# Optimization experiments

Measured on AMD Instinct MI355X. Metric: run time of the kernel, lower is better.

Reference implementation:

```python
"""Hybrid interleaved decoder trunk: DEPTH residual layers alternating between
(A) a short gated depthwise-convolution mixer (LFM2 style) and
(B) forgetting attention (FoX style, data-dependent cumulative log-forget bias,
    QK-norm, no other positional encoding).
Each layer is one pre-RMSNorm mixer sub-layer whose single combined input
projection also yields a SiLU output-gate path (Mamba-block widening), followed by
one output projection added to the residual stream.

Inputs:
  x               (BATCH, SEQ, D_MODEL) float32
  conv_norm_g     (N_CONV, D_MODEL)
  conv_w_in       (N_CONV, D_MODEL, 4*D_MODEL)   columns = [B | C | x | gate]
  conv_w          (N_CONV, CONV_WIDTH, D_MODEL)  depthwise causal conv taps
  conv_w_out      (N_CONV, D_MODEL, D_MODEL)
  attn_norm_g     (N_ATTN, D_MODEL)
  attn_w_in       (N_ATTN, D_MODEL, 4*D_MODEL + N_HEADS) columns = [q | k | v | gate | forget]
  attn_b_f        (N_ATTN, N_HEADS)
  attn_q_norm_g   (N_ATTN, HEAD_DIM)
  attn_k_norm_g   (N_ATTN, HEAD_DIM)
  attn_w_out      (N_ATTN, D_MODEL, D_MODEL)
Output: (BATCH, SEQ, D_MODEL)
"""
import math
import jax, jax.numpy as jnp
from jax import lax

D_MODEL = 1024
BATCH = 1
SEQ = 16384
DEPTH = 2

N_MIXERS = 2
N_CONV = (DEPTH + 1) // 2
N_ATTN = DEPTH // 2
CONV_WIDTH = 3
HEAD_DIM = 64
N_HEADS = D_MODEL // HEAD_DIM
Q_BLOCK = 128
RMS_EPS = 1e-6


def _rmsnorm(x, g):
    xf = x.astype(jnp.float32)
    inv = lax.rsqrt(jnp.mean(xf * xf, axis=-1, keepdims=True) + RMS_EPS)
    return (xf * inv * g.astype(jnp.float32)).astype(x.dtype)


def _short_conv_layer(x, norm_g, w_in, conv_w, w_out):
    h = _rmsnorm(x, norm_g)
    proj = jnp.einsum('bsd,de->bse', h, w_in)
    b_g, c_g, xin, z = jnp.split(proj, 4, axis=-1)
    u = c_g * xin
    y = lax.conv_general_dilated(
        u, conv_w[:, None, :].astype(u.dtype),
        window_strides=(1,), padding=[(CONV_WIDTH - 1, 0)],
        dimension_numbers=('NWC', 'WIO', 'NWC'),
        feature_group_count=D_MODEL)
    y = b_g * y * jax.nn.silu(z)
    return x + jnp.einsum('bse,ed->bsd', y, w_out)


def _forgetting_attention(q, k, v, log_f):
    S = q.shape[2]
    c = jnp.cumsum(log_f, axis=-1)
    scale = 1.0 / math.sqrt(HEAD_DIM)
    kpos = jnp.arange(S)
    neg = jnp.finfo(jnp.float32).min

    def block(i):
        start = i * Q_BLOCK
        qb = lax.dynamic_slice_in_dim(q, start, Q_BLOCK, axis=2)
        cb = lax.dynamic_slice_in_dim(c, start, Q_BLOCK, axis=2)
        s = jnp.einsum('bhqd,bhkd->bhqk', qb, k) * scale
        s = s + cb[..., :, None] - c[..., None, :]
        qpos = start + jnp.arange(Q_BLOCK)
        s = jnp.where(kpos[None, :] <= qpos[:, None], s, neg)
        p = jax.nn.softmax(s, axis=-1)
        return jnp.einsum('bhqk,bhkd->bhqd', p, v)

    out = lax.map(block, jnp.arange(S // Q_BLOCK))
    nb, b, h, qn, dh = out.shape
    return jnp.transpose(out, (1, 2, 0, 3, 4)).reshape(b, h, nb * qn, dh)


def _attn_layer(x, norm_g, w_in, b_f, q_g, k_g, w_out):
    B, S, D = x.shape
    h = _rmsnorm(x, norm_g)
    proj = jnp.einsum('bsd,de->bse', h, w_in)
    q = proj[..., 0 * D:1 * D]
    k = proj[..., 1 * D:2 * D]
    v = proj[..., 2 * D:3 * D]
    z = proj[..., 3 * D:4 * D]
    f_logit = proj[..., 4 * D:].astype(jnp.float32) + b_f.astype(jnp.float32)
    to_heads = lambda t: jnp.transpose(t.reshape(B, S, N_HEADS, HEAD_DIM), (0, 2, 1, 3))
    q = _rmsnorm(to_heads(q), q_g).astype(jnp.float32)
    k = _rmsnorm(to_heads(k), k_g).astype(jnp.float32)
    v = to_heads(v).astype(jnp.float32)
    log_f = jnp.transpose(jax.nn.log_sigmoid(f_logit), (0, 2, 1))
    o = _forgetting_attention(q, k, v, log_f)
    o = jnp.transpose(o, (0, 2, 1, 3)).reshape(B, S, D).astype(x.dtype)
    o = o * jax.nn.silu(z)
    return x + jnp.einsum('bse,ed->bsd', o, w_out)


def setup_inputs(seed: int = 0) -> dict:
    key = jax.random.key(seed)
    ks = jax.random.split(key, 12)
    D = D_MODEL
    s_d = D ** -0.5
    x = jax.random.normal(ks[0], (BATCH, SEQ, D), jnp.float32)
    conv_norm_g = 1.0 + 0.02 * jax.random.normal(ks[1], (N_CONV, D), jnp.float32)
    conv_w_in = jax.random.normal(ks[2], (N_CONV, D, 4 * D), jnp.float32) * s_d
    conv_w = jax.random.normal(ks[3], (N_CONV, CONV_WIDTH, D), jnp.float32) * (CONV_WIDTH ** -0.5)
    conv_w_out = jax.random.normal(ks[4], (N_CONV, D, D), jnp.float32) * s_d
    attn_norm_g = 1.0 + 0.02 * jax.random.normal(ks[5], (N_ATTN, D), jnp.float32)
    attn_w_in = jax.random.normal(ks[6], (N_ATTN, D, 4 * D + N_HEADS), jnp.float32) * s_d
    attn_b_f = jax.random.uniform(ks[7], (N_ATTN, N_HEADS), jnp.float32, 1.0, 4.0)
    attn_q_norm_g = 1.0 + 0.02 * jax.random.normal(ks[8], (N_ATTN, HEAD_DIM), jnp.float32)
    attn_k_norm_g = 1.0 + 0.02 * jax.random.normal(ks[9], (N_ATTN, HEAD_DIM), jnp.float32)
    attn_w_out = jax.random.normal(ks[10], (N_ATTN, D, D), jnp.float32) * s_d
    return {"x": x, "conv_norm_g": conv_norm_g, "conv_w_in": conv_w_in, "conv_w": conv_w,
            "conv_w_out": conv_w_out, "attn_norm_g": attn_norm_g, "attn_w_in": attn_w_in,
            "attn_b_f": attn_b_f, "attn_q_norm_g": attn_q_norm_g, "attn_k_norm_g": attn_k_norm_g,
            "attn_w_out": attn_w_out}


def reference(x, conv_norm_g, conv_w_in, conv_w, conv_w_out, attn_norm_g, attn_w_in,
              attn_b_f, attn_q_norm_g, attn_k_norm_g, attn_w_out):
    for i in range(DEPTH):
        j = i // N_MIXERS
        if i % N_MIXERS == 0:
            x = _short_conv_layer(x, conv_norm_g[j], conv_w_in[j], conv_w[j], conv_w_out[j])
        else:
            x = _attn_layer(x, attn_norm_g[j], attn_w_in[j], attn_b_f[j],
                            attn_q_norm_g[j], attn_k_norm_g[j], attn_w_out[j])
    return x
```

## Files before the change

### kernel.hip

```cpp
#include <hip/hip_runtime.h>
#include <hip/hip_cooperative_groups.h>
#include <cstdio>
#include <cstdint>
namespace cg = cooperative_groups;
namespace pg8 {
#define PG8_LAS __attribute__((address_space(3)))
typedef unsigned short bf16_t;
typedef short bf16x8 __attribute__((ext_vector_type(8)));
typedef float f32x4 __attribute__((ext_vector_type(4)));
typedef unsigned u32x4 __attribute__((ext_vector_type(4)));
constexpr int BM = 256, BK = 64, HALF = 128, HTB = HALF * BK * 2  , STAGE_BYTES = 8 * HTB, NXCD = 8, WGM = 8;

__host__ __device__ __forceinline__ int lds_byte(int r, int c) { const int st = (r >> 4) * 2 + (c >> 5), rr = r & 15, cc = c & 31, ob = rr * 64 + cc * 2; return st * 1024 + (ob ^ (((ob >> 9) & 1) << 5)); }
__host__ __device__ __forceinline__ void stage_rc(int b, int& R, int& C) { const int st = b / 1024, sb = b % 1024, swz = sb ^ (((sb >> 9) & 1) << 5); R = (st >> 1) * 16 + swz / 64; C = (st & 1) * 32 + (swz % 64) / 2; }
__host__ __device__ __forceinline__ int perm32(int rho) { const int n = rho >> 4, i = rho & 15; return 8 * (i >> 2) + 4 * n + (i & 3); }

struct Unit { int pm, pn; };
struct Gemm { const bf16_t* A; const bf16_t* Bt; int M, N, K; };

struct StaticOrder {
    int nM, nN, nwg, G, c;
    __host__ __device__ void init(int M, int N, int G_, int c_) { nM = M / BM; nN = N / BM; nwg = nM * nN; G = G_; c = c_; }
    __host__ __device__ bool next(int i, Unit& u) const {
        const long L = (long)i * G + c; if (L >= nwg) return false;
// ... 69 lines not shown
};
struct EpiAttnIn {
    static constexpr bool PERM = true, AFTER_DRAIN = false;
    bf16_t* Q; bf16_t* K; bf16_t* V; bf16_t* SZ; const float* SSQ; const float* gq; const float* gk; float qscale;
    __device__ __forceinline__ void operator()(const f32x4 (&acc)[2][2][4][2], const Unit& u, int wr, int wc, int fr, int fq) const {
        const int kind = u.pn >> 2, hb = (u.pn & 3) * 4 + wc, row0 = u.pm * BM + wr * 64 + fr, col0 = hb * 64 + 8 * fq;
        bf16_t* base = kind == 0 ? Q : kind == 1 ? K : kind == 2 ? V : SZ;
        const float* g = kind == 0 ? gq : gk; const float post = kind == 0 ? qscale : 1.0f;
        f32x4 gv[2][2];
#pragma unroll
        for (int bj = 0; bj < 2; ++bj)
#pragma unroll
            for (int n = 0; n < 2; ++n) gv[bj][n] = *(const f32x4*)(g + 32 * bj + 8 * fq + 4 * n);
        float rsv[2][4];
#pragma unroll
        for (int ai = 0; ai < 2; ++ai)
#pragma unroll
            for (int m = 0; m < 4; ++m) { const f32x4 sa = *((const f32x4*)(SSQ + (size_t)(row0 + ai * HALF + m * 16) * 16) + fq); rsv[ai][m] = (sa[0] + sa[1]) + (sa[2] + sa[3]); }
#pragma unroll
        for (int ai = 0; ai < 2; ++ai)
#pragma unroll
            for (int m = 0; m < 4; ++m) { float ss = rsv[ai][m]; ss += __shfl_xor(ss, 16); ss += __shfl_xor(ss, 32); rsv[ai][m] = __builtin_amdgcn_rsqf(ss * (1.0f / 1024.0f) + 1e-6f); }
#pragma unroll
        for (int ai = 0; ai < 2; ++ai)
#pragma unroll
            for (int m = 0; m < 4; ++m) { const int row = row0 + ai * HALF + m * 16;
                const float rs = rsv[ai][m];
                f32x4 v[2][2];
#pragma unroll
                for (int bj = 0; bj < 2; ++bj)
#pragma unroll
                    for (int n = 0; n < 2; ++n) v[bj][n] = acc[ai][bj][m][n] * rs;
                if (kind < 2) { float hs = 0.f;
#pragma unroll
                    for (int bj = 0; bj < 2; ++bj)
#pragma unroll
                        for (int n = 0; n < 2; ++n) { const f32x4 x = v[bj][n]; hs += (x[0] * x[0] + x[1] * x[1]) + (x[2] * x[2] + x[3] * x[3]); }
                    hs += __shfl_xor(hs, 16); hs += __shfl_xor(hs, 32);
                    const float r = __builtin_amdgcn_rsqf(hs * (1.0f / 64.0f) + 1e-6f) * post;
#pragma unroll
                    for (int bj = 0; bj < 2; ++bj)
#pragma unroll
                        for (int n = 0; n < 2; ++n) v[bj][n] = v[bj][n] * r * gv[bj][n];
                } else if (kind == 3) {
#pragma unroll
                    for (int bj = 0; bj < 2; ++bj)
#pragma unroll
                        for (int n = 0; n < 2; ++n)
#pragma unroll
                            for (int e = 0; e < 4; ++e) v[bj][n][e] = v[bj][n][e] * sigmoid_f(v[bj][n][e]);
                }
#pragma unroll
                for (int bj = 0; bj < 2; ++bj) { u32x4 w; w.x = cvt_pk_bf16(v[bj][0][0], v[bj][0][1]); w.y = cvt_pk_bf16(v[bj][0][2], v[bj][0][3]); w.z = cvt_pk_bf16(v[bj][1][0], v[bj][1][1]); w.w = cvt_pk_bf16(v[bj][1][2], v[bj][1][3]);
                    *(u32x4*)(base + (size_t)row * 1024 + col0 + 32 * bj) = w; } }
    }
};
struct EpiOut {
    static constexpr bool PERM = true, AFTER_DRAIN = false;
    const bf16_t* X1B; float* OUT;
    __device__ __forceinline__ void operator()(const f32x4 (&acc)[2][2][4][2], const Unit& u, int wr, int wc, int fr, int fq) const {
        const int row0 = u.pm * BM + wr * 64 + fr, col0 = u.pn * BM + wc * 32 + 8 * fq;
#pragma unroll
        for (int ai = 0; ai < 2; ++ai)
#pragma unroll
            for (int m = 0; m < 4; ++m)
#pragma unroll
                for (int bj = 0; bj < 2; ++bj) { const size_t off = (size_t)(row0 + ai * HALF + m * 16) * 1024 + col0 + bj * HALF; const u32x4 w = *(const u32x4*)(X1B + off);
                    const f32x4 b0 = {__uint_as_float(w.x << 16), __uint_as_float(w.x & 0xffff0000u), __uint_as_float(w.y << 16), __uint_as_float(w.y & 0xffff0000u)};
                    const f32x4 b1 = {__uint_as_float(w.z << 16), __uint_as_float(w.z & 0xffff0000u), __uint_as_float(w.w << 16), __uint_as_float(w.w & 0xffff0000u)};
                    __builtin_nontemporal_store(b0 + acc[ai][bj][m][0], (f32x4*)(OUT + off)); __builtin_nontemporal_store(b1 + acc[ai][bj][m][1], (f32x4*)(OUT + off + 4)); }
    }
};

template <class Epi, class Sched, bool ALIGN_EPI = false, bool SP2 = false>
__device__ __forceinline__ void gemm_phase(PG8_LAS unsigned char* lds, const Gemm g, const Sched& S, const Epi& E) {
    int tid_ = threadIdx.x; asm volatile("" : "+v"(tid_));
    const int tid = tid_, wid = __builtin_amdgcn_readfirstlane(tid >> 6), lane = tid & 63, wr = wid >> 2, wc = wid & 3, fr = lane & 15, fq = lane >> 4;
    const int K = g.K, nt = K / BK;
    unsigned voffA[2], voffB[2];
#pragma unroll
    for (int i = 0; i < 2; ++i) { int R, C; stage_rc(tid * 16 + i * 8192, R, C); const int Rb = Epi::PERM ? ((R & ~31) + perm32(R & 31)) : R;
        voffA[i] = (unsigned)(R * K + C) * 2u; voffB[i] = (unsigned)(Rb * K + C) * 2u; }
    const size_t kstep = (size_t)(BK * 2);
    const size_t hstep = (size_t)HALF * K * 2;
    const size_t tstep = 2 * hstep;
    const unsigned ldsw = (unsigned)wid * 1024u;
    const int aoff = lds_byte(wr * 64 + fr, fq * 8), boff = lds_byte(wc * 32 + fr, fq * 8);
#define PG8_SA(b, h) (((b) * 2 + (h)) * HTB)
#define PG8_SB(b, h) ((4 + (b) * 2 + (h)) * HTB)
#define PG8_STAGE(bufoff, gbase, voff) do { _Pragma("unroll") for (int _i = 0; _i < 2; ++_i) \
        __builtin_amdgcn_global_load_lds((const unsigned*)((const char*)(gbase) + (voff)[_i]), (PG8_LAS unsigned*)(lds + (bufoff) + ldsw + _i * 8192), 16, 0, 0); } while (0)
#define PG8_LDA(dst, b, h) do { _Pragma("unroll") for (int m = 0; m < 4; ++m) _Pragma("unroll") for (int k = 0; k < 2; ++k) dst[m][k] = *(const PG8_LAS bf16x8*)(lds + PG8_SA(b, h) + aoff + m * 2048 + k * 1024); } while (0)
#define PG8_LDB(dst, b, h) do { _Pragma("unroll") for (int n = 0; n < 2; ++n) _Pragma("unroll") for (int k = 0; k < 2; ++k) dst[n][k] = *(const PG8_LAS bf16x8*)(lds + PG8_SB(b, h) + boff + n * 2048 + k * 1024); } while (0)
#define PG8_MMA(ai, bj, At, Bt) do { __builtin_amdgcn_s_setprio(1); _Pragma("unroll") for (int m = 0; m < 4; ++m) _Pragma("unroll") for (int n = 0; n < 2; ++n) _Pragma("unroll") for (int k = 0; k < 2; ++k) \
        acc[ai][bj][m][n] = __builtin_amdgcn_mfma_f32_16x16x32_bf16(Bt[n][k], At[m][k], acc[ai][bj][m][n], 0, 0, 0); __builtin_amdgcn_s_setprio(0); } while (0)
#define PG8_WAIT_V(n) asm volatile("s_waitcnt vmcnt(" #n ")" ::: "memory")
#define PG8_WAIT_L(n) asm volatile("s_waitcnt lgkmcnt(" #n ")" ::: "memory")
#define PG8_BAR __builtin_amdgcn_s_barrier()
#define PG8_SCHED __builtin_amdgcn_sched_barrier(0)
    Unit cur, nxt; int ui = 0;
    if (!S.next(0, cur)) return;
    f32x4 acc[2][2][4][2];
#pragma unroll
    for (int a = 0; a < 2; ++a)
#pragma unroll
        for (int b = 0; b < 2; ++b)
#pragma unroll
// ... 138 lines not shown
  float a=max3f(p0[0],p0[1],p1[0]),b=max3f(p0[2],p0[3],p1[1]);a=max3f(a,p1[2],p1[3]);
  #pragma unroll
  for(int r=4;r<16;r+=4){a=max3f(a,p0[r],p0[r+1]);b=max3f(b,p0[r+2],p0[r+3]);a=max3f(a,p1[r],p1[r+1]);b=max3f(b,p1[r+2],p1[r+3]);}
  const float m=max2f(a,b);
  auto rr=__builtin_amdgcn_permlane32_swap(__float_as_uint(m),__float_as_uint(m),false,false);
  return max2f(__uint_as_float(rr[0]),__uint_as_float(rr[1]));
}
__device__ __forceinline__ void pv(f32x16*o,int vb,bf16x8 pa0,bf16x8 pa1,bf16x8 pa2,bf16x8 pa3){
  #pragma unroll
  for(int d0=0;d0<2;++d0){s16x4 lo[4],hi[4];
    #pragma unroll
    for(int ks=0;ks<4;++ks){
      asm volatile("ds_read_b64_tr_b16 %0,%1 offset:%c2":"=&v"(lo[ks]):"v"(vb),"i"(d0*4096+ks*1024):"memory");
      asm volatile("ds_read_b64_tr_b16 %0,%1 offset:%c2":"=&v"(hi[ks]):"v"(vb),"i"(d0*4096+ks*1024+512):"memory");}
    asm volatile("s_waitcnt lgkmcnt(0)":::"memory");SBAR();
    #define PK(k) (bf16x8){lo[k][0],lo[k][1],lo[k][2],lo[k][3],hi[k][0],hi[k][1],hi[k][2],hi[k][3]}
    o[d0]=__builtin_amdgcn_mfma_f32_32x32x16_bf16(pa0,PK(0),o[d0],0,0,0);
    o[d0]=__builtin_amdgcn_mfma_f32_32x32x16_bf16(pa1,PK(1),o[d0],0,0,0);
    o[d0]=__builtin_amdgcn_mfma_f32_32x32x16_bf16(pa2,PK(2),o[d0],0,0,0);
    o[d0]=__builtin_amdgcn_mfma_f32_32x32x16_bf16(pa3,PK(3),o[d0],0,0,0);
    #undef PK
  }
}

#ifndef ATTN_STORE16
#define ATTN_STORE16(p,v) (*(u32x4*)(p)=(v))
#endif
typedef float f32x4v __attribute__((ext_vector_type(4)));
__device__ __forceinline__ void attn_tables(int h,int qb,const float*__restrict__ TOT,float negTH,int ui,char*shm,int lane){
  typedef __attribute__((address_space(3))) float lds_f; typedef __attribute__((address_space(3))) int lds_i;
  const lds_cptr shmL=(lds_cptr)shm; lds_f* rtab=(lds_f*)(shmL+LDS_RT)+ui*256; lds_i* tsw=(lds_i*)(shmL+LDS_RT+8192);
  const int j0=4*qb; const float* tp=TOT+h*(SEQ/KVBLK); const int base=j0-1-4*lane;
  const float v0=base>=0?tp[base>=0?base:0]:0.f, v1=base-1>=0?tp[base-1>=0?base-1:0]:0.f, v2=base-2>=0?tp[base-2>=0?base-2:0]:0.f, v3=base-3>=0?tp[base-3>=0?base-3:0]:0.f;
  const float s0=v0,s1=s0+v1,s2=s1+v2,s3=s2+v3; float inc=s3;
  _Pragma("unroll") for(int o=1;o<64;o<<=1){const float y=__shfl_up(inc,o); if(lane>=o)inc+=y;}
  const float off=inc-s3; const float S0=off+s0,S1=off+s1,S2=off+s2,S3=off+s3;
  int cnt=((base>=0&&(S0-v0)>=negTH)?1:0)+((base-1>=0&&(S1-v1)>=negTH)?1:0)+((base-2>=0&&(S2-v2)>=negTH)?1:0)+((base-3>=0&&(S3-v3)>=negTH)?1:0);
  _Pragma("unroll") for(int o=1;o<64;o<<=1)cnt+=__shfl_xor(cnt,o);
  if(base>=0)rtab[base]=-S0; if(base-1>=0)rtab[base-1]=-S1; if(base-2>=0)rtab[base-2]=-S2; if(base-3>=0)rtab[base-3]=-S3;
  if(lane==0){const float a=tp[j0],b2=tp[j0+1],c=tp[j0+2]; rtab[j0]=0.f; rtab[j0+1]=a; rtab[j0+2]=a+b2; rtab[j0+3]=a+b2+c; tsw[ui]=(j0-cnt)&~1;}
}
__device__ __forceinline__ void attn_tables_fin(int qb,float v0,float v1,float v2,float v3,float a,float b2,float c,float negTH,int ui,char*shm,int lane){
  typedef __attribute__((address_space(3))) float lds_f; typedef __attribute__((address_space(3))) int lds_i;
  const lds_cptr shmL=(lds_cptr)shm; lds_f* rtab=(lds_f*)(shmL+LDS_RT)+ui*256; lds_i* tsw=(lds_i*)(shmL+LDS_RT+8192);
  const int j0=4*qb; const int base=j0-1-4*lane;
  const float s0=v0,s1=s0+v1,s2=s1+v2,s3=s2+v3; float inc=s3;
  _Pragma("unroll") for(int o=1;o<64;o<<=1){const float y=__shfl_up(inc,o); if(lane>=o)inc+=y;}
  const float off=inc-s3; const float S0=off+s0,S1=off+s1,S2=off+s2,S3=off+s3;
  int cnt=((base>=0&&(S0-v0)>=negTH)?1:0)+((base-1>=0&&(S1-v1)>=negTH)?1:0)+((base-2>=0&&(S2-v2)>=negTH)?1:0)+((base-3>=0&&(S3-v3)>=negTH)?1:0);
  _Pragma("unroll") for(int o=1;o<64;o<<=1)cnt+=__shfl_xor(cnt,o);
  if(base>=0)rtab[base]=-S0; if(base-1>=0)rtab[base-1]=-S1; if(base-2>=0)rtab[base-2]=-S2; if(base-3>=0)rtab[base-3]=-S3;
  if(lane==0){ rtab[j0]=0.f; rtab[j0+1]=a; rtab[j0+2]=a+b2; rtab[j0+3]=a+b2+c; tsw[ui]=(j0-cnt)&~1;}
}
__device__ __forceinline__ int q_unit(int q,unsigned n){ return 8*(8*(int)(n>>3)+q)+(int)(n&7u); }
__device__ __forceinline__ int q_take(unsigned*ctr,int x,unsigned n){
  if(n<(unsigned)(NUNITS/8)) return q_unit(x,n);
  for(int t=1;t<8;++t){ const int q=(x+t)&7; const unsigned m=__hip_atomic_fetch_add(ctr+64*q,1u,__ATOMIC_RELAXED,__HIP_MEMORY_SCOPE_AGENT); if(m<(unsigned)(NUNITS/8)) return q_unit(q,m); }
  return NUNITS; }
__device__ __forceinline__ float bflo(unsigned w){return __uint_as_float(w<<16);} __device__ __forceinline__ float bfhi(unsigned w){return __uint_as_float(w&0xffff0000u);}
template<int THRL> __device__ __forceinline__ void attn_unit(int h,int qb,const bf16*Q,const bf16*__restrict__ K,const bf16*__restrict__ V,const bf16*__restrict__ SZ,bf16*O,const float*__restrict__ CL,int ui,unsigned*ctr,int xq,const float*__restrict__ TOT,float negTH,const __attribute__((address_space(3))) int*hor,char*shm){
  int tid_=threadIdx.x; asm volatile("":"+v"(tid_)); const int tid=tid_,lane=tid&63,r32=lane&31,hi=lane>>5; const int wid=__builtin_amdgcn_readfirstlane(tid>>6);
  const int q0=qb*QB;
  typedef __attribute__((address_space(3))) float lds_f; typedef __attribute__((address_space(3))) int lds_i;
  const lds_cptr shmL=(lds_cptr)shm;
  lds_f* c2l=(lds_f*)(shmL+LDS_C2); const lds_f* rtab=(const lds_f*)(shmL+LDS_RT)+ui*256; const lds_i* tsw=(const lds_i*)(shmL+LDS_RT+8192);
  const int ts=__builtin_amdgcn_readfirstlane(tsw[ui]);
  const lds_cptr c2p=shmL+LDS_C2+hi*16;
  const long rowbase=0;
  const bf16*Qw=Q+(long)(q0+wid*QBLK)*DM+h*D;
  const bf16*Kh=K+(long)ts*KVBLK*DM+h*D,*Vh=V+(long)ts*KVBLK*DM+h*D;
  #define INITLD(P0,P1,t) do{ const __attribute__((address_space(3))) f32x4v* cp_=(const __attribute__((address_space(3))) f32x4v*)(c2p+(t)*256); \
    _Pragma("unroll") for(int g_=0;g_<4;++g_){ const f32x4v a_=cp_[2*g_], b_=cp_[8+2*g_]; \
      P0[4*g_]=a_[0];P0[4*g_+1]=a_[1];P0[4*g_+2]=a_[2];P0[4*g_+3]=a_[3]; P1[4*g_]=b_[0];P1[4*g_+1]=b_[1];P1[4*g_+2]=b_[2];P1[4*g_+3]=b_[3]; } }while(0)
  #define INITSUB(P0,P1) do{ const float nm_=-mhat; _Pragma("unroll") for(int r=0;r<16;++r){P0[r]=nm_-P0[r];P1[r]=nm_-P1[r];} }while(0)
  #define CBIAS(P0,P1,t) do{ const __attribute__((address_space(3))) f32x4v* cp_=(const __attribute__((address_space(3))) f32x4v*)(c2p+(t)*256); \
    _Pragma("unroll") for(int g_=0;g_<4;++g_){ const f32x4v a_=cp_[2*g_], b_=cp_[8+2*g_]; \
      P0[4*g_]-=a_[0];P0[4*g_+1]-=a_[1];P0[4*g_+2]-=a_[2];P0[4*g_+3]-=a_[3]; P1[4*g_]-=b_[0];P1[4*g_+1]-=b_[1];P1[4*g_+2]-=b_[2];P1[4*g_+3]-=b_[3]; SBAR(); } }while(0)
  const unsigned lds0=(unsigned)(uintptr_t)shm;
  float*wsf=(float*)(shm+LDS_WS)+wid*64;
  const bf16*ksrc=Kh+(long)lane*DM+wid*8;
  const bf16*vsrc=Vh+(long)(16*(wid&3)+(lane>>2))*DM+(wid>>2)*32+(lane&3)*8;
  const unsigned kdst=lds0+LDS_K+wid*1024, vdst=lds0+LDS_V+wid*1024;
  #define DMA_K(t,slot) glds16(ksrc+(long)(t)*KVBLK*DM,(unsigned)__builtin_amdgcn_readfirstlane(kdst+(slot)))
  #define DMA_V(t,slot) glds16(vsrc+(long)(t)*KVBLK*DM,(unsigned)__builtin_amdgcn_readfirstlane(vdst+(slot)))
  const int vb0=(int)(lds0+LDS_V)+((lane>>4)&1)*32+(lane&3)*8+(4*hi+((lane&15)>>2))*64;
  const char*Kbase=shm+LDS_K; bf16x8 kf[8];
  const lds_cptr shm3=(lds_cptr)shm; const lds_cptr kp0=shm3+LDS_K+hi*1024+r32*16; const lds_cptr vp0=shm3+LDS_V+((lane>>4)&1)*32+(lane&3)*8+(4*hi+((lane&15)>>2))*64;
  const int NT=(q0+QB)/KVBLK-ts;
  DMA_K(0,0);DMA_V(0,0);DMA_K(1,SLOTB);
  bf16x8 qr[4];
  #pragma unroll
  for(int d0=0;d0<4;++d0)qr[d0]=*reinterpret_cast<const bf16x8*>(&Qw[(long)r32*DM+d0*16+hi*8]);
  float mhat=0.f,l_reg=0.f;f32x16 o[2];o[0]=f32x16{};o[1]=f32x16{};const f32x16 zero16=f32x16{};
  const int qrel=wid*QBLK+r32;
  #define CMASK(P0,P1,t) do{int jb_=(t)-(NT-4); if(jb_>=0)cmask(P0,P1,jb_,qrel,hi);}while(0)
  bool resc=false;
  #define START(P0,P1) do{ const float rm=rowmax(P0,P1); resc=false; \
    { const float dl=rm; mhat=fadd_s(mhat,dl); \
      _Pragma("unroll") for(int r=0;r<16;++r){P0[r]=fsub_s(P0[r],dl);P1[r]=fsub_s(P1[r],dl);} \
      } \
    _Pragma("unroll") for(int r=0;r<16;++r)P0[r]=__builtin_amdgcn_exp2f(P0[r]); }while(0)
  #define RESC() do{ if(resc){ asm volatile("s_waitcnt lgkmcnt(0)":::"memory"); \
      _Pragma("unroll") for(int d_=0;d_<2;++d_) _Pragma("unroll") for(int r=0;r<16;++r)o[d_][r]*=wsf[crow(r,hi)]; } }while(0)
  f32x16 pA0,pA1,pB0,pB1;
  int sl_prev=0,sl_cur=0,sl_next=SLOTB;
  #define ROT() do{sl_prev=sl_cur;sl_cur=sl_next;sl_next=(sl_next==(NSLOT-1)*SLOTB)?0:sl_next+SLOTB;}while(0)
  DMA_K(2,2*SLOTB);
  { const float* clp=CL+(long)h*SEQ+ts*KVBLK; const int n=(q0+QB)-ts*KVBLK;
    for(int i0=tid;i0<n;i0+=4*NW*64){ float cv[4];
      _Pragma("unroll") for(int j=0;j<4;++j){ const int i=i0+j*NW*64; cv[j]=clp[i<n?i:0]; }
      _Pragma("unroll") for(int j=0;j<4;++j){ const int i=i0+j*NW*64; if(i<n) c2l[i]=(cv[j]+rtab[(ts*KVBLK+i)>>6])*1.4426950408889634f; } } }
  unsigned nraw=0u; if(wid==0&&lane==0)nraw=__hip_atomic_fetch_add(ctr+64*xq,1u,__ATOMIC_RELAXED,__HIP_MEMORY_SCOPE_AGENT);
  WAIT_BAR(3);
  qkt(pA0,pA1,Kbase,qr,zero16,r32,hi);asm volatile("s_nop 15\n\ts_nop 7":"+v"(pA0),"+v"(pA1));CBIAS(pA0,pA1,0);CMASK(pA0,pA1,0);
  START(pA0,pA1);
  _Pragma("unroll") for(int r=0;r<16;++r)pA1[r]=__builtin_amdgcn_exp2f(pA1[r]);
  INITLD(pB0,pB1,1); INITSUB(pB0,pB1);
  WAIT_BAR(0);
  DMA_K(3,0);DMA_V(1,SLOTB);
  ROT();
  kload8(kf,kp0+sl_cur);
  WAIT_BAR(2);
  s16x4 vlo[8],vhi[8]; u32x4 pw0,pw1,pw2,pw3;
  #define PKW(P,B) cvtpk_s(P[B],P[B+1])
  #define PAF(k) __builtin_bit_cast(bf16x8,pw##k)
  #define VFR(i) (bf16x8){vlo[i][0],vlo[i][1],vlo[i][2],vlo[i][3],vhi[i][0],vhi[i][1],vhi[i][2],vhi[i][3]}
  #define PIN(x) asm volatile("":"+v"(x))
  #define MX3(a,b,c) __builtin_fmaxf(__builtin_fmaxf((a),(b)),(c))
  #define GAPA(MF,A0,A1,A2,A3,W0,W1,PW) do{ MF; sacc+=A0; sacc+=A1; sacc+=A2; sacc+=A3; PIN(sacc); W0; W1; PIN(PW); SBAR(); }while(0)
  #define EX(v) __builtin_amdgcn_exp2f(v)
  #define GAPB(MF,X,B) do{ MF; X[B]=EX(X[B]); X[B+1]=EX(X[B+1]); X[B+2]=EX(X[B+2]); X[B+3]=EX(X[B+3]); PIN(X); SBAR(); }while(0)
  #define VRD(i) do{ vlo[i]=vtr(vp_+(((i)>>2)*4096+((i)&3)*1024)); vhi[i]=vtr(vp_+(((i)>>2)*4096+((i)&3)*1024+512)); }while(0)
  #define KRD(G,j) do{ if(G){ kload2(kf,kp0+sl_next,j); SBAR(); } }while(0)
  #define STEP(C0,C1,P0,P1,t,GK,GV,GL,ZL) do{ SBAR(); \
    const lds_cptr vp_=vp0+sl_prev; \
    VRD(0); SBAR(); float sacc=(P0[0]+P0[1]); \
    GAPA(C0=__builtin_amdgcn_mfma_f32_32x32x16_bf16(kf[0],qr[0],C0,0,0,0), P0[2],P0[3],P0[4],P0[5],     pw0[0]=PKW(P0,0), pw0[1]=PKW(P0,2), pw0); \
    VRD(4); SBAR(); GAPA(C1=__builtin_amdgcn_mfma_f32_32x32x16_bf16(kf[1],qr[0],C1,0,0,0), P0[6],P0[7],P0[8],P0[9],     pw0[2]=PKW(P0,4), pw0[3]=PKW(P0,6), pw0); \
    VRD(1); SBAR(); GAPA(C0=__builtin_amdgcn_mfma_f32_32x32x16_bf16(kf[2],qr[1],C0,0,0,0),   P0[10],P0[11],P0[12],P0[13], pw1[0]=PKW(P0,8), pw1[1]=PKW(P0,10), pw1); \
    VRD(5); SBAR(); GAPA(C1=__builtin_amdgcn_mfma_f32_32x32x16_bf16(kf[3],qr[1],C1,0,0,0),   P0[14],P0[15],P1[0],P1[1],   pw1[2]=PKW(P0,12),pw1[3]=PKW(P0,14), pw1); \
    VRD(2); SBAR(); GAPA(C0=__builtin_amdgcn_mfma_f32_32x32x16_bf16(kf[4],qr[2],C0,0,0,0),   P1[2],P1[3],P1[4],P1[5],     pw2[0]=PKW(P1,0), pw2[1]=PKW(P1,2), pw2); \
    VRD(6); SBAR(); GAPA(C1=__builtin_amdgcn_mfma_f32_32x32x16_bf16(kf[5],qr[2],C1,0,0,0),   P1[6],P1[7],P1[8],P1[9],     pw2[2]=PKW(P1,4), pw2[3]=PKW(P1,6), pw2); \
    VRD(3); SBAR(); GAPA(C0=__builtin_amdgcn_mfma_f32_32x32x16_bf16(kf[6],qr[3],C0,0,0,0),   P1[10],P1[11],P1[12],P1[13], pw3[0]=PKW(P1,8), pw3[1]=PKW(P1,10), pw3); \
    VRD(7); SBAR(); GAPA(C1=__builtin_amdgcn_mfma_f32_32x32x16_bf16(kf[7],qr[3],C1,0,0,0),   P1[14],P1[15],0.f,0.f,       pw3[2]=PKW(P1,12),pw3[3]=PKW(P1,14), pw3); \
    l_reg+=sacc; \
    if(GK){DMA_K((t)+3,sl_cur);} if(GV){DMA_V((t)+1,sl_next);} \
    CMASK(C0,C1,t); \
    { float a=MX3(C0[0],C0[1],C1[0]),b=MX3(C0[2],C0[3],C1[1]); a=MX3(a,C1[2],C1[3]); \
      _Pragma("unroll") for(int r=4;r<16;r+=4){a=MX3(a,C0[r],C0[r+1]);b=MX3(b,C0[r+2],C0[r+3]);a=MX3(a,C1[r],C1[r+1]);b=MX3(b,C1[r+2],C1[r+3]);} \
      float rm=__builtin_fmaxf(a,b); { auto rr=__builtin_amdgcn_permlane32_swap(__float_as_uint(rm),__float_as_uint(rm),false,false); rm=__builtin_fmaxf(__uint_as_float(rr[0]),__uint_as_float(rr[1])); } \
      resc=false; \
      if(__builtin_expect(__any(rm>(float)THRL),0)){ const float dl=__builtin_fmaxf(rm,0.f); mhat+=dl; \
        _Pragma("unroll") for(int r=0;r<16;++r){C0[r]-=dl;C1[r]-=dl;} \
        const float f=__builtin_amdgcn_exp2f(-dl); l_reg*=f; if(hi==0)wsf[r32]=f; resc=true; } } \
    SBAR(); \
    if(GL){INITLD(P0,P1,(t)+1);} if(ZL){ _Pragma("unroll") for(int i_=0;i_<4;++i_) zg[i_]=*(const u32x4*)(Zw+(long)(i_*8)*DM); } SBAR(); \
    GAPB(o[0]=__builtin_amdgcn_mfma_f32_32x32x16_bf16(PAF(0),VFR(0),o[0],0,0,0), C0,0); \
    GAPB(o[1]=__builtin_amdgcn_mfma_f32_32x32x16_bf16(PAF(0),VFR(4),o[1],0,0,0), C0,4); \
    KRD(GL,0); GAPB(o[0]=__builtin_amdgcn_mfma_f32_32x32x16_bf16(PAF(1),VFR(1),o[0],0,0,0), C0,8); \
    KRD(GL,1); GAPB(o[1]=__builtin_amdgcn_mfma_f32_32x32x16_bf16(PAF(1),VFR(5),o[1],0,0,0), C0,12); \
    KRD(GL,2); GAPB(o[0]=__builtin_amdgcn_mfma_f32_32x32x16_bf16(PAF(2),VFR(2),o[0],0,0,0), C1,0); \
    KRD(GL,3); GAPB(o[1]=__builtin_amdgcn_mfma_f32_32x32x16_bf16(PAF(2),VFR(6),o[1],0,0,0), C1,4); \
    GAPB(o[0]=__builtin_amdgcn_mfma_f32_32x32x16_bf16(PAF(3),VFR(3),o[0],0,0,0), C1,8); \
    GAPB(o[1]=__builtin_amdgcn_mfma_f32_32x32x16_bf16(PAF(3),VFR(7),o[1],0,0,0), C1,12); \
    if(GL){INITSUB(P0,P1);} \
    }while(0)
  u32x4 zg[4]; const bf16*Zw=nullptr;
  int t=1;
  #undef CMASK
  #define CMASK(P0,P1,t) do{}while(0)
  for(;t+5<NT;t+=2){
    STEP(pB0,pB1,pA0,pA1,t,true,true,true,false);     WAIT_BAR(2); RESC(); ROT();
    STEP(pA0,pA1,pB0,pB1,t+1,true,true,true,false);   WAIT_BAR(2); RESC(); ROT();
  }
  #undef CMASK
  #define CMASK(P0,P1,t) do{int jb_=(t)-(NT-4); if(jb_>=0)cmask(P0,P1,jb_,qrel,hi);}while(0)
  #define ENDW(tt) do{ if((tt)+3<NT){WAIT_BAR(2);} else if((tt)+2<NT){WAIT_BAR(1);} else {WAIT_BAR(0);} }while(0)
  for(;t+1<NT;t+=2){
    STEP(pB0,pB1,pA0,pA1,t,(t+3<NT),(t+1<NT),(t+1<NT),false);       ENDW(t);   RESC(); ROT();
    STEP(pA0,pA1,pB0,pB1,t+1,(t+4<NT),(t+2<NT),(t+2<NT),false);     ENDW(t+1); RESC(); ROT();
  }
  int lane_e=lane; asm volatile("":"+v"(lane_e)); const long eoff=(long)(lane_e>>3)*DM+(lane_e&7)*8;
  Zw=SZ+(rowbase+q0+wid*QBLK)*DM+h*D+eoff;
  STEP(pB0,pB1,pA0,pA1,NT-1,false,false,false,true); RESC();
  int nxt_=NUNITS,qbn_=0; float tv0=0.f,tv1=0.f,tv2=0.f,tv3=0.f,ta=0.f,tb=0.f,tc=0.f;
  if(wid==0){ int nx_=NUNITS; if(lane==0)nx_=q_take(ctr,xq,nraw); nxt_=__builtin_amdgcn_readfirstlane(nx_);
    if(nxt_<NUNITS){ const int hn_=__builtin_amdgcn_readfirstlane(hor[nxt_>>6]); qbn_=(NQB-1)-(nxt_&(NQB-1));
      const float* tp=TOT+hn_*(SEQ/KVBLK); const int j0n=4*qbn_, base=j0n-1-4*lane;
      tv0=base>=0?tp[base>=0?base:0]:0.f; tv1=base-1>=0?tp[base-1>=0?base-1:0]:0.f; tv2=base-2>=0?tp[base-2>=0?base-2:0]:0.f; tv3=base-3>=0?tp[base-3>=0?base-3:0]:0.f;
      ta=tp[j0n]; tb=tp[j0n+1]; tc=tp[j0n+2]; } }
  { float sacc=pB0[0]+pB0[1]; _Pragma("unroll") for(int r=2;r<16;++r)sacc+=pB0[r]; _Pragma("unroll") for(int r=0;r<16;++r)sacc+=pB1[r]; l_reg+=sacc;
    pw0=(u32x4){PKW(pB0,0),PKW(pB0,2),PKW(pB0,4),PKW(pB0,6)};pw1=(u32x4){PKW(pB0,8),PKW(pB0,10),PKW(pB0,12),PKW(pB0,14)};pw2=(u32x4){PKW(pB1,0),PKW(pB1,2),PKW(pB1,4),PKW(pB1,6)};pw3=(u32x4){PKW(pB1,8),PKW(pB1,10),PKW(pB1,12),PKW(pB1,14)};
    SBAR(); pv(o,vb0+sl_cur,PAF(0),PAF(1),PAF(2),PAF(3)); }
  #undef PKW
  #undef PAF
  #undef VFR
  #undef PIN
  #undef MX3
  #undef GAPA
  #undef GAPB
  #undef EX
  #undef VRD
  #undef KRD
  #undef STEP
  #undef ENDW
  {auto rr=__builtin_amdgcn_permlane32_swap(__float_as_uint(l_reg),__float_as_uint(l_reg),false,false);l_reg=__uint_as_float(rr[0])+__uint_as_float(rr[1]);}
  if(hi==0)wsf[32+r32]=l_reg;asm volatile("s_waitcnt lgkmcnt(0)":::"memory");
  float rli[16];
  #pragma unroll
  for(int r=0;r<16;++r)rli[r]=__builtin_amdgcn_rcpf(wsf[32+crow(r,hi)]);
  bf16*Ow=O+(rowbase+q0+wid*QBLK)*DM+h*D+eoff;
  { bf16*stg=(bf16*)(shm+LDS_OST)+wid*2048;
    #pragma unroll
    for(int r=0;r<16;++r){const int orow=crow(r,hi);
      #pragma unroll
      for(int d0=0;d0<2;++d0)stg[orow*64+d0*32+r32]=__float2bfloat16(o[d0][r]*rli[r]);}
    asm volatile("s_waitcnt lgkmcnt(0)":::"memory");
    #pragma unroll
    for(int i=0;i<4;++i){const int row=i*8+(lane_e>>3),ch=lane_e&7; const u32x4 v=*(const u32x4*)(stg+row*64+ch*8); u32x4 w;
      _Pragma("unroll") for(int c=0;c<4;++c)w[c]=cvtpk_s(bflo(v[c])*bflo(zg[i][c]),bfhi(v[c])*bfhi(zg[i][c]));
      ATTN_STORE16(Ow+(long)(i*8)*DM,w);} }
  if(wid==0){ const int ns=ui^1;
    if(nxt_<NUNITS){ attn_tables_fin(qbn_,tv0,tv1,tv2,tv3,ta,tb,tc,negTH,ns,shm,lane); }
    if(lane==0)((__attribute__((address_space(3))) int*)((lds_cptr)shm+LDS_RT+8192+32))[ns]=nxt_; }
  asm volatile("s_waitcnt lgkmcnt(0)\n\ts_barrier":::"memory");
  #undef CBIAS
  #undef INITLD
  #undef INITSUB
  #undef DMA_K
  #undef DMA_V
  #undef CMASK
  #undef START
  #undef RESC
  #undef ROT
}
constexpr int ATTN_LDS_BYTES=LDS_ALL;
#undef SBAR
#undef WAIT_BAR
}
// ... 216 lines not shown
          asm volatile("s_waitcnt vmcnt(0)" ::: "memory"); __syncthreads(); }
        pg8::EpiConvOut E{XN, RMS0, conv_norm_g, X1B, SSQ};
        pg8::gemm_phase<pg8::EpiConvOut, pg8::StaticOrder, true, true>(ldsL + RING_OFF, g, S, E);
    }
    if (args.cg_seams) grid.sync(); else xcd_barrier(bar);

    {
        typedef float f32x4m __attribute__((ext_vector_type(4)));
        LAS float* part = (LAS float*)(ldsL + RING_OFF);
        for (int chunk = bx; chunk < SEQ / 64; chunk += G) {
            const int t0 = chunk * 64, fr = lane & 15, fq = lane >> 4;
            const f32x4* sp = (const f32x4*)(SSQ + (size_t)(t0 + lane) * 16); const f32x4 sa = sp[0], sb = sp[1], sc = sp[2], sd = sp[3];
            f32x4m acc[4];
#pragma unroll
            for (int rb = 0; rb < 4; ++rb) acc[rb] = (f32x4m){0.f, 0.f, 0.f, 0.f};
#pragma unroll
            for (int ks = 0; ks < 4; ++ks) { const int k0 = wave * 128 + ks * 32 + fq * 8;
                const bf16x8 b = *(const bf16x8*)(Wft + (size_t)fr * D + k0);
#pragma unroll
                for (int rb = 0; rb < 4; ++rb) { const bf16x8 a = *(const bf16x8*)(X1B + (size_t)(t0 + rb * 16 + fr) * D + k0); acc[rb] = __builtin_amdgcn_mfma_f32_16x16x32_bf16(a, b, acc[rb], 0, 0, 0); } }
#pragma unroll
            for (int rb = 0; rb < 4; ++rb)
#pragma unroll
                for (int j = 0; j < 4; ++j) part[(wave * 64 + rb * 16 + fq * 4 + j) * 16 + fr] = acc[rb][j];
            __syncthreads();
            { const int row = t0 + lane;
              const float ss = ((sa[0] + sa[1]) + (sa[2] + sa[3])) + ((sb[0] + sb[1]) + (sb[2] + sb[3])) + ((sc[0] + sc[1]) + (sc[2] + sc[3])) + ((sd[0] + sd[1]) + (sd[2] + sd[3]));
              const float rs = 1.f / sqrtf(ss * (1.0f / 1024.0f) + RMS_EPS);
#pragma unroll
              for (int hh = 0; hh < 2; ++hh) { const int h = 2 * wave + hh; float v = 0.f;
#pragma unroll
                  for (int w = 0; w < 8; ++w) v += part[(w * 64 + lane) * 16 + h];
                  const float logit = v * rs + attn_b_f[h];
                  float lf = fminf(logit, 0.f) - 0.6931471805599453f * __builtin_amdgcn_logf(1.0f + __builtin_amdgcn_exp2f(-1.4426950408889634f * fabsf(logit)));
#pragma unroll
                  for (int o = 1; o < 64; o <<= 1) { const float y = __shfl_up(lf, o); if (lane >= o) lf += y; }
                  CL[(size_t)h * SEQ + row] = lf; if (lane == 63) TOT[h * (SEQ / 64) + chunk] = lf; } }
            asm volatile("s_waitcnt lgkmcnt(0)" ::: "memory"); __builtin_amdgcn_s_barrier(); asm volatile("" ::: "memory");
        }
    }
    {
        pg8::Gemm g{X1B, W3t, SEQ, NIN, D}; pg8::StaticOrder S; S.init(SEQ, NIN, G, bx);
        pg8::EpiAttnIn E{Qb, Kb, Vb, SZ, SSQ, q_g, k_g, attn_body::C2};
        pg8::gemm_phase<pg8::EpiAttnIn, pg8::StaticOrder, true, true>(ldsL + RING_OFF, g, S, E);
    }
        LAS int* hor = (LAS int*)(ldsL + HOR_OFF);
        float mq = 0.f, mk = 0.f;
        for (int i = 0; i < HD; ++i) { mq = fmaxf(mq, fabsf(q_g[i])); mk = fmaxf(mk, fabsf(k_g[i])); }
        const float negTH = -(20.0f + 2.0f * 8.2f * mq * mk);
        if (tid < H) { const float me = attn_b_f[tid]; int rank = 0;
            for (int h2 = 0; h2 < H; ++h2) { const float o = attn_b_f[h2]; rank += ((o > me) || (o == me && h2 < tid)) ? 1 : 0; }
            hor[rank] = tid; }
        unsigned* ctr = (unsigned*)(ws + WS_CTL) + CW_QUEUE;
        const int xq = (int)(bar.x & 7u);
        unsigned first_raw = 0u; if (wave == 0 && lane == 0) first_raw = __hip_atomic_fetch_add(ctr + 64 * xq, 1u, __ATOMIC_RELAXED, __HIP_MEMORY_SCOPE_AGENT);
    if (args.cg_seams) grid.sync(); else xcd_barrier(bar);

    {
        LAS int* idw = (LAS int*)(ldsL + RING_OFF + attn_body::LDS_RT + 8192 + 32);
        if (wave == 0) { int nx_ = attn_body::NUNITS; if (lane == 0) nx_ = attn_body::q_take(ctr, xq, first_raw); const int nxt = __builtin_amdgcn_readfirstlane(nx_);
            if (nxt < attn_body::NUNITS) attn_body::attn_tables(__builtin_amdgcn_readfirstlane(hor[nxt >> 6]), 63 - (nxt & 63), TOT, negTH, 0, (char*)lds + RING_OFF, lane);
            if (lane == 0) idw[0] = nxt; }
        __syncthreads();
        for (int k = 0;; ++k) { const int cur = __builtin_amdgcn_readfirstlane(idw[k & 1]); if (cur >= attn_body::NUNITS) break;
            const int h = __builtin_amdgcn_readfirstlane(hor[cur >> 6]), qb = 63 - (cur & 63);
            attn_body::attn_unit<60>(h, qb, (const attn_body::bf16*)Qb, (const attn_body::bf16*)Kb, (const attn_body::bf16*)Vb, (const attn_body::bf16*)SZ, (attn_body::bf16*)OG, CL, k & 1, ctr, xq, TOT, negTH, hor, (char*)lds + RING_OFF); }
    }
    if (args.cg_seams) grid.sync(); else xcd_barrier(bar);

    {
        pg8::Gemm g{OG, W4t, SEQ, D, D}; pg8::StaticOrder S; S.init(SEQ, D, G, bx);
        pg8::EpiOut E{X1B, out};
        pg8::gemm_phase<pg8::EpiOut, pg8::StaticOrder, true, true>(ldsL + RING_OFF, g, S, E);
    }
}

extern "C" void kernel_launch(void* const* d_in, const int* in_sizes, int n_in, void* d_out, int out_size, void* d_ws, size_t ws_size, hipStream_t stream) {
    static int grid = 0;
    if (grid == 0) {
        if (n_in != 11 ||   false || in_sizes[0] != SEQ * D || out_size != SEQ * D || ws_size < WS_END) { fprintf(stderr, "kernel_launch: unexpected shapes (n_in %d, in0 %d, out %d, ws %zu); nothing launched\n", n_in, n_in > 0 ? in_sizes[0] : -1, out_size, ws_size); grid = -1; return; }
        int dev = 0, cus = 0, per_cu = 0;
        if (hipGetDevice(&dev) != hipSuccess || hipDeviceGetAttribute(&cus, hipDeviceAttributeMultiprocessorCount, dev) != hipSuccess) { grid = -1; return; }
        if (hipFuncSetAttribute((const void*)fwd_megakernel, hipFuncAttributeMaxDynamicSharedMemorySize, LDS_BYTES) != hipSuccess) { fprintf(stderr, "kernel_launch: hipFuncSetAttribute failed\n"); grid = -1; return; }
        if (hipOccupancyMaxActiveBlocksPerMultiprocessor(&per_cu, (const void*)fwd_megakernel, NWAVES * 64, LDS_BYTES) != hipSuccess || per_cu < 1) { fprintf(stderr, "kernel_launch: occupancy query says %d\n", per_cu); per_cu = 1; }
        (void)hipGetLastError();
        grid = cus; if (grid * NWAVES < H * (SEQ / 256)) { fprintf(stderr, "kernel_launch: needs >= 128 CUs\n"); grid = -1; return; }
    }
    if (grid < 0) return;
    if (hipMemsetAsync((char*)d_ws + WS_CTL, 0, CTL_ZERO_BYTES, stream) != hipSuccess) { fprintf(stderr, "kernel_launch: hipMemsetAsync failed\n"); return; }
    Args a{};
    for (int i = 0; i < 11; ++i) a.in[i] = (const float*)d_in[i];
    a.out = (float*)d_out; a.ws = (unsigned char*)d_ws; a.cg_seams = 0; a.pad = 0;
    void* kargs[] = {&a};
    hipError_t e = hipLaunchCooperativeKernel((const void*)fwd_megakernel, dim3(grid), dim3(NWAVES * 64), kargs, LDS_BYTES, stream);
    if (e != hipSuccess) fprintf(stderr, "kernel_launch: cooperative launch failed: %s (grid %d)\n", hipGetErrorString(e), grid);
}
```

Before: 471.2 us.

## Store K/V head-major and replace per-XCD work queues with one global counter

The attention-input epilogue now writes K and V (kinds 1 and 2) in a head-major [head][seq][64] layout, and the attention unit reads K/V tiles with a 64-element row stride. Each tile DMA then pulls contiguous 128-byte rows instead of rows strided by the full model width. The eight per-XCD sharded work queues with cross-queue stealing are replaced by a single global atomic counter, which simplifies unit dispatch. The trade-off is more contention on one atomic and the loss of the XCD-local ordering of units, which may hurt L2 reuse of K/V per head.

Result: no change. 467.0 us (-0.9%).

```diff
diff --git a/kernel.hip b/kernel.hip
--- a/kernel.hip
+++ b/kernel.hip
@@ -145,7 +145,9 @@
                 }
 #pragma unroll
                 for (int bj = 0; bj < 2; ++bj) { u32x4 w; w.x = cvt_pk_bf16(v[bj][0][0], v[bj][0][1]); w.y = cvt_pk_bf16(v[bj][0][2], v[bj][0][3]); w.z = cvt_pk_bf16(v[bj][1][0], v[bj][1][1]); w.w = cvt_pk_bf16(v[bj][1][2], v[bj][1][3]);
-                    *(u32x4*)(base + (size_t)row * 1024 + col0 + 32 * bj) = w; } }
+                    const size_t off = (kind == 1 || kind == 2) ? ((size_t)hb * 16384 + row) * 64 + 8 * fq + 32 * bj
+                                                                 : (size_t)row * 1024 + col0 + 32 * bj;
+                    *(u32x4*)(base + off) = w; } }
     }
 };
 struct EpiOut {
@@ -390,13 +392,8 @@
   if(base>=0)rtab[base]=-S0; if(base-1>=0)rtab[base-1]=-S1; if(base-2>=0)rtab[base-2]=-S2; if(base-3>=0)rtab[base-3]=-S3;
   if(lane==0){ rtab[j0]=0.f; rtab[j0+1]=a; rtab[j0+2]=a+b2; rtab[j0+3]=a+b2+c; tsw[ui]=(j0-cnt)&~1;}
 }
-__device__ __forceinline__ int q_unit(int q,unsigned n){ return 8*(8*(int)(n>>3)+q)+(int)(n&7u); }
-__device__ __forceinline__ int q_take(unsigned*ctr,int x,unsigned n){
-  if(n<(unsigned)(NUNITS/8)) return q_unit(x,n);
-  for(int t=1;t<8;++t){ const int q=(x+t)&7; const unsigned m=__hip_atomic_fetch_add(ctr+64*q,1u,__ATOMIC_RELAXED,__HIP_MEMORY_SCOPE_AGENT); if(m<(unsigned)(NUNITS/8)) return q_unit(q,m); }
-  return NUNITS; }
 __device__ __forceinline__ float bflo(unsigned w){return __uint_as_float(w<<16);} __device__ __forceinline__ float bfhi(unsigned w){return __uint_as_float(w&0xffff0000u);}
-template<int THRL> __device__ __forceinline__ void attn_unit(int h,int qb,const bf16*Q,const bf16*__restrict__ K,const bf16*__restrict__ V,const bf16*__restrict__ SZ,bf16*O,const float*__restrict__ CL,int ui,unsigned*ctr,int xq,const float*__restrict__ TOT,float negTH,const __attribute__((address_space(3))) int*hor,char*shm){
+template<int THRL> __device__ __forceinline__ void attn_unit(int h,int qb,const bf16*Q,const bf16*__restrict__ K,const bf16*__restrict__ V,const bf16*__restrict__ SZ,bf16*O,const float*__restrict__ CL,int ui,unsigned*ctr,const float*__restrict__ TOT,float negTH,const __attribute__((address_space(3))) int*hor,char*shm){
   int tid_=threadIdx.x; asm volatile("":"+v"(tid_)); const int tid=tid_,lane=tid&63,r32=lane&31,hi=lane>>5; const int wid=__builtin_amdgcn_readfirstlane(tid>>6);
   const int q0=qb*QB;
   typedef __attribute__((address_space(3))) float lds_f; typedef __attribute__((address_space(3))) int lds_i;
@@ -406,7 +403,7 @@
   const lds_cptr c2p=shmL+LDS_C2+hi*16;
   const long rowbase=0;
   const bf16*Qw=Q+(long)(q0+wid*QBLK)*DM+h*D;
-  const bf16*Kh=K+(long)ts*KVBLK*DM+h*D,*Vh=V+(long)ts*KVBLK*DM+h*D;
+  const bf16*Kh=K+((long)h*SEQ+(long)ts*KVBLK)*D,*Vh=V+((long)h*SEQ+(long)ts*KVBLK)*D;
   #define INITLD(P0,P1,t) do{ const __attribute__((address_space(3))) f32x4v* cp_=(const __attribute__((address_space(3))) f32x4v*)(c2p+(t)*256); \
     _Pragma("unroll") for(int g_=0;g_<4;++g_){ const f32x4v a_=cp_[2*g_], b_=cp_[8+2*g_]; \
       P0[4*g_]=a_[0];P0[4*g_+1]=a_[1];P0[4*g_+2]=a_[2];P0[4*g_+3]=a_[3]; P1[4*g_]=b_[0];P1[4*g_+1]=b_[1];P1[4*g_+2]=b_[2];P1[4*g_+3]=b_[3]; } }while(0)
@@ -416,11 +413,11 @@
       P0[4*g_]-=a_[0];P0[4*g_+1]-=a_[1];P0[4*g_+2]-=a_[2];P0[4*g_+3]-=a_[3]; P1[4*g_]-=b_[0];P1[4*g_+1]-=b_[1];P1[4*g_+2]-=b_[2];P1[4*g_+3]-=b_[3]; SBAR(); } }while(0)
   const unsigned lds0=(unsigned)(uintptr_t)shm;
   float*wsf=(float*)(shm+LDS_WS)+wid*64;
-  const bf16*ksrc=Kh+(long)lane*DM+wid*8;
-  const bf16*vsrc=Vh+(long)(16*(wid&3)+(lane>>2))*DM+(wid>>2)*32+(lane&3)*8;
+  const bf16*ksrc=Kh+(long)lane*D+wid*8;
+  const bf16*vsrc=Vh+(long)(16*(wid&3)+(lane>>2))*D+(wid>>2)*32+(lane&3)*8;
   const unsigned kdst=lds0+LDS_K+wid*1024, vdst=lds0+LDS_V+wid*1024;
-  #define DMA_K(t,slot) glds16(ksrc+(long)(t)*KVBLK*DM,(unsigned)__builtin_amdgcn_readfirstlane(kdst+(slot)))
-  #define DMA_V(t,slot) glds16(vsrc+(long)(t)*KVBLK*DM,(unsigned)__builtin_amdgcn_readfirstlane(vdst+(slot)))
+  #define DMA_K(t,slot) glds16(ksrc+(long)(t)*KVBLK*D,(unsigned)__builtin_amdgcn_readfirstlane(kdst+(slot)))
+  #define DMA_V(t,slot) glds16(vsrc+(long)(t)*KVBLK*D,(unsigned)__builtin_amdgcn_readfirstlane(vdst+(slot)))
   const int vb0=(int)(lds0+LDS_V)+((lane>>4)&1)*32+(lane&3)*8+(4*hi+((lane&15)>>2))*64;
   const char*Kbase=shm+LDS_K; bf16x8 kf[8];
   const lds_cptr shm3=(lds_cptr)shm; const lds_cptr kp0=shm3+LDS_K+hi*1024+r32*16; const lds_cptr vp0=shm3+LDS_V+((lane>>4)&1)*32+(lane&3)*8+(4*hi+((lane&15)>>2))*64;
@@ -448,7 +445,7 @@
     for(int i0=tid;i0<n;i0+=4*NW*64){ float cv[4];
       _Pragma("unroll") for(int j=0;j<4;++j){ const int i=i0+j*NW*64; cv[j]=clp[i<n?i:0]; }
       _Pragma("unroll") for(int j=0;j<4;++j){ const int i=i0+j*NW*64; if(i<n) c2l[i]=(cv[j]+rtab[(ts*KVBLK+i)>>6])*1.4426950408889634f; } } }
-  unsigned nraw=0u; if(wid==0&&lane==0)nraw=__hip_atomic_fetch_add(ctr+64*xq,1u,__ATOMIC_RELAXED,__HIP_MEMORY_SCOPE_AGENT);
+  unsigned nraw=0u; if(wid==0&&lane==0)nraw=__hip_atomic_fetch_add(ctr,1u,__ATOMIC_RELAXED,__HIP_MEMORY_SCOPE_AGENT);
   WAIT_BAR(3);
   qkt(pA0,pA1,Kbase,qr,zero16,r32,hi);asm volatile("s_nop 15\n\ts_nop 7":"+v"(pA0),"+v"(pA1));CBIAS(pA0,pA1,0);CMASK(pA0,pA1,0);
   START(pA0,pA1);
@@ -522,7 +519,7 @@
   Zw=SZ+(rowbase+q0+wid*QBLK)*DM+h*D+eoff;
   STEP(pB0,pB1,pA0,pA1,NT-1,false,false,false,true); RESC();
   int nxt_=NUNITS,qbn_=0; float tv0=0.f,tv1=0.f,tv2=0.f,tv3=0.f,ta=0.f,tb=0.f,tc=0.f;
-  if(wid==0){ int nx_=NUNITS; if(lane==0)nx_=q_take(ctr,xq,nraw); nxt_=__builtin_amdgcn_readfirstlane(nx_);
+  if(wid==0){ nxt_=__builtin_amdgcn_readfirstlane((int)nraw);
     if(nxt_<NUNITS){ const int hn_=__builtin_amdgcn_readfirstlane(hor[nxt_>>6]); qbn_=(NQB-1)-(nxt_&(NQB-1));
       const float* tp=TOT+hn_*(SEQ/KVBLK); const int j0n=4*qbn_, base=j0n-1-4*lane;
       tv0=base>=0?tp[base>=0?base:0]:0.f; tv1=base-1>=0?tp[base-1>=0?base-1:0]:0.f; tv2=base-2>=0?tp[base-2>=0?base-2:0]:0.f; tv3=base-3>=0?tp[base-3>=0?base-3:0]:0.f;
@@ -845,19 +842,18 @@
             for (int h2 = 0; h2 < H; ++h2) { const float o = attn_b_f[h2]; rank += ((o > me) || (o == me && h2 < tid)) ? 1 : 0; }
             hor[rank] = tid; }
         unsigned* ctr = (unsigned*)(ws + WS_CTL) + CW_QUEUE;
-        const int xq = (int)(bar.x & 7u);
-        unsigned first_raw = 0u; if (wave == 0 && lane == 0) first_raw = __hip_atomic_fetch_add(ctr + 64 * xq, 1u, __ATOMIC_RELAXED, __HIP_MEMORY_SCOPE_AGENT);
+        unsigned first_raw = 0u; if (wave == 0 && lane == 0) first_raw = __hip_atomic_fetch_add(ctr, 1u, __ATOMIC_RELAXED, __HIP_MEMORY_SCOPE_AGENT);
     if (args.cg_seams) grid.sync(); else xcd_barrier(bar);
 
     {
         LAS int* idw = (LAS int*)(ldsL + RING_OFF + attn_body::LDS_RT + 8192 + 32);
-        if (wave == 0) { int nx_ = attn_body::NUNITS; if (lane == 0) nx_ = attn_body::q_take(ctr, xq, first_raw); const int nxt = __builtin_amdgcn_readfirstlane(nx_);
+        if (wave == 0) { const int nxt = __builtin_amdgcn_readfirstlane((int)first_raw);
             if (nxt < attn_body::NUNITS) attn_body::attn_tables(__builtin_amdgcn_readfirstlane(hor[nxt >> 6]), 63 - (nxt & 63), TOT, negTH, 0, (char*)lds + RING_OFF, lane);
             if (lane == 0) idw[0] = nxt; }
         __syncthreads();
         for (int k = 0;; ++k) { const int cur = __builtin_amdgcn_readfirstlane(idw[k & 1]); if (cur >= attn_body::NUNITS) break;
             const int h = __builtin_amdgcn_readfirstlane(hor[cur >> 6]), qb = 63 - (cur & 63);
-            attn_body::attn_unit<60>(h, qb, (const attn_body::bf16*)Qb, (const attn_body::bf16*)Kb, (const attn_body::bf16*)Vb, (const attn_body::bf16*)SZ, (attn_body::bf16*)OG, CL, k & 1, ctr, xq, TOT, negTH, hor, (char*)lds + RING_OFF); }
+            attn_body::attn_unit<60>(h, qb, (const attn_body::bf16*)Qb, (const attn_body::bf16*)Kb, (const attn_body::bf16*)Vb, (const attn_body::bf16*)SZ, (attn_body::bf16*)OG, CL, k & 1, ctr, TOT, negTH, hor, (char*)lds + RING_OFF); }
     }
     if (args.cg_seams) grid.sync(); else xcd_barrier(bar);
 
```
